# Kernel tuning notes

Hardware: AMD Instinct MI355X
Metric: run time of the kernel (lower is better)

Reference implementation:

```python
"""One layer of a hybrid decoder trunk with parallel head groups (Hymba-style).

Per layer (pre-RMSNorm everywhere, plain residual adds):
  x = x + 0.5 * SwiGLU_1(RMSNorm(x))                       # macaron half-step FFN (before mixing)
  h = RMSNorm(x)
  [attn_q|attn_k|attn_v|m_q|m_k|m_v|m_o|m_i|m_f] = h @ W_in  # ONE combined input projection
  y_A = differential attention (4 heads, NoPE, causal, 128-query blocks)
  y_B = mLSTM matrix memory (4 heads, causal conv on q/k, exp input gate,
        sigmoid forget gate, max stabiliser, chunkwise-parallel scan)
  x = x + concat(y_A, y_B) @ W_out                         # ONE output projection
  x = x + 0.5 * SwiGLU_2(RMSNorm(x))                       # macaron half-step FFN (after mixing)
out = RMSNorm_final(x)

Inputs: x (BATCH, SEQ, D_MODEL) float32 plus per-layer parameters stacked on a
leading DEPTH axis. Output: (BATCH, SEQ, D_MODEL).
"""
import math
import jax, jax.numpy as jnp
from jax import lax
import numpy as np

D_MODEL = 2048
BATCH = 1
SEQ = 16384
DEPTH = 1

D_MIX = D_MODEL
A_HEADS = 4
A_HEAD_DIM = 128
A_VDIM = 2 * A_HEAD_DIM
A_WIDTH = A_HEADS * A_VDIM
Q_BLOCK = 128
M_HEADS = 4
M_QK_DIM = 128
M_VDIM = 256
M_WIDTH = M_HEADS * M_VDIM
M_CHUNK = 128
CONV_K = 4
GATE_CAP = 15.0
D_FF = 256 * ((8 * D_MODEL // 3 + 255) // 256)
EPS = 1e-6

SPLIT_SIZES = [
    A_HEADS * 2 * A_HEAD_DIM,
    A_HEADS * 2 * A_HEAD_DIM,
    A_WIDTH,
    M_HEADS * M_QK_DIM,
    M_HEADS * M_QK_DIM,
    M_WIDTH,
    M_WIDTH,
    M_HEADS,
    M_HEADS,
]
N_IN = sum(SPLIT_SIZES)


def rmsnorm(x, g):
    x32 = x.astype(jnp.float32)
    y = x32 * lax.rsqrt(jnp.mean(x32 * x32, axis=-1, keepdims=True) + EPS)
    return (y * g.astype(jnp.float32)).astype(x.dtype)


def swiglu(h, w_gate, w_up, w_down):
    return (jax.nn.silu(h @ w_gate) * (h @ w_up)) @ w_down


def diff_attention(q, k, v, lam, head_gain, lam_init):
    B, S = q.shape[0], q.shape[1]
    nb = S // Q_BLOCK
    q = q * (A_HEAD_DIM ** -0.5)
    qb = q.reshape(B, nb, Q_BLOCK, A_HEADS, 2, A_HEAD_DIM).transpose(1, 0, 2, 3, 4, 5)
    kpos = jnp.arange(S)

    def block(args):
        qi, i = args
        s = jnp.einsum('bqhcd,bkhcd->bhcqk', qi, k).astype(jnp.float32)
        qpos = i * Q_BLOCK + jnp.arange(Q_BLOCK)
        mask = kpos[None, :] <= qpos[:, None]
        a = jax.nn.softmax(jnp.where(mask, s, -jnp.inf), axis=-1)
        w = a[:, :, 0] - lam * a[:, :, 1]
        return jnp.einsum('bhqk,bkhe->bqhe', w.astype(v.dtype), v)

    o = lax.map(block, (qb, jnp.arange(nb)))
    o = o.transpose(1, 0, 2, 3, 4).reshape(B, S, A_HEADS, A_VDIM)
    o = rmsnorm(o, head_gain) * (1.0 - lam_init)
    return o.reshape(B, S, A_WIDTH)


def causal_dwconv(x, w, b):
    y = lax.conv_general_dilated(
        x, w.astype(x.dtype), window_strides=(1,), padding=[(CONV_K - 1, 0)],
        dimension_numbers=('NWC', 'WIO', 'NWC'), feature_group_count=x.shape[-1])
    return y + b.astype(x.dtype)


def mlstm_chunkwise(q, k, v, i_pre, f_pre):
    B, S = q.shape[0], q.shape[1]
    nc = S // M_CHUNK
    L = M_CHUNK
    q = q.astype(jnp.float32) * (M_QK_DIM ** -0.5)
    k = k.astype(jnp.float32)
    v = v.astype(jnp.float32)

    def to_chunks(t):
        return t.reshape(B, nc, L, M_HEADS, t.shape[-1]).transpose(1, 0, 3, 2, 4)

    def gate_chunks(t):
        return t.reshape(B, nc, L, M_HEADS).transpose(1, 0, 3, 2)

    log_f = jax.nn.log_sigmoid(f_pre)
    xs = (to_chunks(q), to_chunks(k), to_chunks(v), gate_chunks(i_pre), gate_chunks(log_f))
    tri = jnp.tril(jnp.ones((L, L), dtype=bool))

    def step(carry, inp):
        C, n, m = carry
        qc, kc, vc, ig, lf = inp
        b = jnp.cumsum(lf, axis=-1)
        d_log = b[..., :, None] - b[..., None, :] + ig[..., None, :]
        d_log = jnp.where(tri, d_log, -jnp.inf)
        inter = b + m[..., None]
        m_t = jnp.maximum(inter, jnp.max(d_log, axis=-1))
        s_w = jnp.einsum('bhtd,bhsd->bhts', qc, kc) * jnp.exp(d_log - m_t[..., None])
        g = jnp.exp(inter - m_t)
        num = g[..., None] * jnp.einsum('bhtd,bhde->bhte', qc, C) + jnp.einsum('bhts,bhse->bhte', s_w, vc)
        den = g * jnp.einsum('bhtd,bhd->bht', qc, n) + jnp.sum(s_w, axis=-1)
        den = jnp.maximum(jnp.abs(den), jnp.exp(-m_t))
        h = num / den[..., None]
        b_last = b[..., -1]
        w_log = b_last[..., None] - b + ig
        m_new = jnp.maximum(b_last + m, jnp.max(w_log, axis=-1))
        ws = jnp.exp(w_log - m_new[..., None])
        g_state = jnp.exp(b_last + m - m_new)
        C_new = g_state[..., None, None] * C + jnp.einsum('bhs,bhsd,bhse->bhde', ws, kc, vc)
        n_new = g_state[..., None] * n + jnp.einsum('bhs,bhsd->bhd', ws, kc)
        return (C_new, n_new, m_new), h

    init = (jnp.zeros((B, M_HEADS, M_QK_DIM, M_VDIM), jnp.float32),
            jnp.zeros((B, M_HEADS, M_QK_DIM), jnp.float32),
            jnp.zeros((B, M_HEADS), jnp.float32))
    _, h = lax.scan(step, init, xs)
    return h.transpose(1, 0, 3, 2, 4).reshape(B, S, M_HEADS, M_VDIM)


def setup_inputs(seed: int = 0) -> dict:
    key = jax.random.key(seed)
    ks = jax.random.split(key, 24)
    f32 = jnp.float32

    def nrm(k, shape, scale):
        return jax.random.normal(k, shape, f32) * scale

    def gain(k, shape):
        return 1.0 + 0.02 * jax.random.normal(k, shape, f32)

    f_bias = jnp.linspace(3.0, 6.0, M_HEADS, dtype=f32)[None, :] + nrm(ks[13], (DEPTH, M_HEADS), 0.1)
    return {
        'x': nrm(ks[0], (BATCH, SEQ, D_MODEL), 1.0),
        'ffn1_norm': gain(ks[1], (DEPTH, D_MODEL)),
        'ffn1_w_gate': nrm(ks[2], (DEPTH, D_MODEL, D_FF), D_MODEL ** -0.5),
        'ffn1_w_up': nrm(ks[3], (DEPTH, D_MODEL, D_FF), D_MODEL ** -0.5),
        'ffn1_w_down': nrm(ks[4], (DEPTH, D_FF, D_MODEL), D_FF ** -0.5),
        'mix_norm': gain(ks[5], (DEPTH, D_MODEL)),
        'w_in': nrm(ks[6], (DEPTH, D_MODEL, N_IN), D_MODEL ** -0.5),
        'lam_q1': nrm(ks[7], (DEPTH, A_HEAD_DIM), 0.1),
        'lam_k1': nrm(ks[8], (DEPTH, A_HEAD_DIM), 0.1),
        'lam_q2': nrm(ks[9], (DEPTH, A_HEAD_DIM), 0.1),
        'lam_k2': nrm(ks[10], (DEPTH, A_HEAD_DIM), 0.1),
        'attn_head_norm': gain(ks[11], (DEPTH, A_HEADS, A_VDIM)),
        'conv_w': nrm(ks[12], (DEPTH, CONV_K, 1, 2 * M_HEADS * M_QK_DIM), CONV_K ** -0.5),
        'conv_b': nrm(ks[14], (DEPTH, 2 * M_HEADS * M_QK_DIM), 0.01),
        'b_igate': nrm(ks[15], (DEPTH, M_HEADS), 0.1),
        'b_fgate': f_bias,
        'mlstm_head_norm': gain(ks[16], (DEPTH, M_HEADS, M_VDIM)),
        'w_out': nrm(ks[17], (DEPTH, D_MIX, D_MODEL), D_MIX ** -0.5),
        'ffn2_norm': gain(ks[18], (DEPTH, D_MODEL)),
        'ffn2_w_gate': nrm(ks[19], (DEPTH, D_MODEL, D_FF), D_MODEL ** -0.5),
        'ffn2_w_up': nrm(ks[20], (DEPTH, D_MODEL, D_FF), D_MODEL ** -0.5),
        'ffn2_w_down': nrm(ks[21], (DEPTH, D_FF, D_MODEL), D_FF ** -0.5),
        'final_norm': gain(ks[22], (D_MODEL,)),
    }


def reference(x, ffn1_norm, ffn1_w_gate, ffn1_w_up, ffn1_w_down, mix_norm, w_in,
              lam_q1, lam_k1, lam_q2, lam_k2, attn_head_norm, conv_w, conv_b,
              b_igate, b_fgate, mlstm_head_norm, w_out, ffn2_norm, ffn2_w_gate,
              ffn2_w_up, ffn2_w_down, final_norm):
    B, S, _ = x.shape
    split_idx = list(np.cumsum(SPLIT_SIZES)[:-1])
    for l in range(DEPTH):
        x = x + 0.5 * swiglu(rmsnorm(x, ffn1_norm[l]), ffn1_w_gate[l], ffn1_w_up[l], ffn1_w_down[l])

        h = rmsnorm(x, mix_norm[l])
        a_q, a_k, a_v, m_q, m_k, m_v, m_o, m_i, m_f = jnp.split(h @ w_in[l], split_idx, axis=-1)

        lam_init = 0.8 - 0.6 * math.exp(-0.3 * l)
        lam = (jnp.exp(jnp.sum(lam_q1[l].astype(jnp.float32) * lam_k1[l].astype(jnp.float32)))
               - jnp.exp(jnp.sum(lam_q2[l].astype(jnp.float32) * lam_k2[l].astype(jnp.float32)))
               + lam_init)
        y_a = diff_attention(
            a_q.reshape(B, S, A_HEADS, 2, A_HEAD_DIM),
            a_k.reshape(B, S, A_HEADS, 2, A_HEAD_DIM),
            a_v.reshape(B, S, A_HEADS, A_VDIM),
            lam, attn_head_norm[l], lam_init)

        qk = jax.nn.silu(causal_dwconv(jnp.concatenate([m_q, m_k], axis=-1), conv_w[l], conv_b[l]))
        mq, mk = jnp.split(qk, 2, axis=-1)
        i_pre = m_i.astype(jnp.float32) + b_igate[l].astype(jnp.float32)
        f_pre = m_f.astype(jnp.float32) + b_fgate[l].astype(jnp.float32)
        i_pre = GATE_CAP * jnp.tanh(i_pre / GATE_CAP)
        f_pre = GATE_CAP * jnp.tanh(f_pre / GATE_CAP)
        hm = mlstm_chunkwise(
            mq.reshape(B, S, M_HEADS, M_QK_DIM),
            mk.reshape(B, S, M_HEADS, M_QK_DIM),
            m_v.reshape(B, S, M_HEADS, M_VDIM),
            i_pre, f_pre)
        hm = rmsnorm(hm, mlstm_head_norm[l]).reshape(B, S, M_WIDTH).astype(x.dtype)
        y_b = hm * jax.nn.sigmoid(m_o)

        x = x + jnp.concatenate([y_a, y_b], axis=-1) @ w_out[l]

        x = x + 0.5 * swiglu(rmsnorm(x, ffn2_norm[l]), ffn2_w_gate[l], ffn2_w_up[l], ffn2_w_down[l])
    return rmsnorm(x, final_norm)
```

## Files before the change

### kernel.hip

```cpp
#include <hip/hip_runtime.h>
#include <hip/hip_bf16.h>
#include <hip/hip_cooperative_groups.h>
#include <cstdio>
#include <cstdint>
namespace cg = cooperative_groups;

#ifndef MK_SPLIT
#define MK_SPLIT 0
#endif

namespace pg8 {
#define PG8_LAS __attribute__((address_space(3)))
typedef unsigned short bf16_t;
typedef short bf16x8 __attribute__((ext_vector_type(8)));
typedef float f32x4 __attribute__((ext_vector_type(4)));
typedef unsigned u32x4 __attribute__((ext_vector_type(4)));
constexpr int BM = 256, BK = 64, HALF = 128, HTB = HALF * BK * 2  , STAGE_BYTES = 8 * HTB, NXCD = 8, WGM = 8;

__host__ __device__ __forceinline__ int lds_byte(int r, int c) { const int st = (r >> 4) * 2 + (c >> 5), rr = r & 15, cc = c & 31, ob = rr * 64 + cc * 2; return st * 1024 + (ob ^ (((ob >> 9) & 1) << 5)); }
__host__ __device__ __forceinline__ void stage_rc(int b, int& R, int& C) { const int st = b / 1024, sb = b % 1024, swz = sb ^ (((sb >> 9) & 1) << 5); R = (st >> 1) * 16 + swz / 64; C = (st & 1) * 32 + (swz % 64) / 2; }
__host__ __device__ __forceinline__ int perm32(int rho) { const int n = rho >> 4, i = rho & 15; return 8 * (i >> 2) + 4 * n + (i & 3); }

struct Unit { int pm, pn; };
struct Gemm { const bf16_t* A; const bf16_t* Bt; int M, N, K; };
// ... 527 lines not shown
        if (64 * (T) + 32 * vh + 31 > qlo) { const int dq_ = qm - 64 * (T) - 32 * vh; \
            _Pragma("unroll") for (int r = 0; r < 16; ++r) { const int cc_ = (r & 3) + 8 * (r >> 2); if ((unsigned)(dq_ - cc_) >= 16384u) p[r] = -__builtin_inff(); } } \
        pmax_ = p[0]; \
        _Pragma("unroll") for (int r = 1; r < 16; ++r) pmax_ = fmaxf(pmax_, p[r]); \
        { auto rr_ = __builtin_amdgcn_permlane32_swap(__float_as_uint(pmax_), __float_as_uint(pmax_), false, false); pmax_ = fmaxf(__uint_as_float(rr_[0]), __uint_as_float(rr_[1])); } \
        if (hi == 0) XM[vh * 32 + r32] = pmax_; } while (0)
#define A5_SOFTMAX() do { \
        pmax_ = fmaxf(pmax_, XM[(vh ^ 1) * 32 + r32]); \
        float mn_; \
        if (__builtin_expect(__all((pmax_ - m_reg) * SCALE <= THR), 1)) { mn_ = m_reg; alpha_ = 1.f; } \
        else { mn_ = fmaxf(m_reg, pmax_); alpha_ = __builtin_amdgcn_exp2f((m_reg - mn_) * C2); m_reg = mn_; } \
        { const float mnL_ = -mn_ * C2; float ps_ = 0.f; \
          _Pragma("unroll") for (int r = 0; r < 16; ++r) { p[r] = __builtin_amdgcn_exp2f(fmaf(p[r], C2, mnL_)); ps_ += p[r]; } \
          auto rr_ = __builtin_amdgcn_permlane32_swap(__float_as_uint(ps_), __float_as_uint(ps_), false, false); ps_ = __uint_as_float(rr_[0]) + __uint_as_float(rr_[1]); \
          l_reg = l_reg * alpha_ + ps_; } \
        A4_PK(p, 0, pm0_); A4_PK(p, 8, pm1_); \
        *(bf16x8*)(X + vh * 2048 + lane * 16) = pm0_; *(bf16x8*)(X + vh * 2048 + 1024 + lane * 16) = pm1_; \
        if (hi == 0) AL[r32] = alpha_; } while (0)
    f32x16 p; float pmax_, alpha_ = 1.f; bf16x8 pm0_, pm1_;
    A4_LOAD(0); A4_VMW(); A4_WRITE(0); A6_LOADK(64); A4_VMW(); A6_WRITEK(1); A6_LOADV(64); if (2 < NT) A6_LOADK(128);
    __syncthreads();
    A5_QK(0, 0); A5_MAX(0);
    __syncthreads();
    A5_SOFTMAX();
    __syncthreads();
#define A6_STEP(t, B) do { \
        bf16x8 pa0, pa1, pa2, pa3; \
        { const bf16x8 po0_ = *(const bf16x8*)(X + (B) * 4096 + (vh ^ 1) * 2048 + lane * 16), po1_ = *(const bf16x8*)(X + (B) * 4096 + (vh ^ 1) * 2048 + 1024 + lane * 16); \
          if (vh == 0) { pa0 = pm0_; pa1 = pm1_; pa2 = po0_; pa3 = po1_; } else { pa0 = po0_; pa1 = po1_; pa2 = pm0_; pa3 = pm1_; } } \
        const float cand_ = fmaxf(pmax_, XM[(B) * 64 + (vh ^ 1) * 32 + r32]);                         \
        const bool more1_ = (t) + 1 < NT; \
        if (more1_) { A4_VMW(); A6_WRITEV((B) ^ 1); if ((t) + 2 < NT) A6_LOADV(((t) + 2) * 64); }     \
        if (more1_) A5_QK((t) + 1, (B) ^ 1); \
        pv_tile<2 * (B), false>(o, vb0, pa0, pa1, pa2, pa3, true); \
        if (!__all((cand_ - m_reg) * SCALE <= THR)) {                                      \
            const float mn_ = fmaxf(m_reg, cand_), al_ = __builtin_amdgcn_exp2f((m_reg - mn_) * C2); m_reg = mn_; l_reg *= al_; \
            if (hi == 0) AL[r32] = al_; asm volatile("s_waitcnt lgkmcnt(0)" ::: "memory"); \
            _Pragma("unroll") for (int d_ = 0; d_ < 4; ++d_) _Pragma("unroll") for (int r = 0; r < 16; ++r) o[d_][r] *= AL[crow(r, hi)]; } \
        if (more1_) { \
            if (64 * ((t) + 1) + 32 * vh + 31 > qlo) { const int dq_ = qm - 64 * ((t) + 1) - 32 * vh; \
                _Pragma("unroll") for (int r = 0; r < 16; ++r) { const int cc_ = (r & 3) + 8 * (r >> 2); if ((unsigned)(dq_ - cc_) >= 16384u) p[r] = -__builtin_inff(); } } \
            pmax_ = p[0]; \
            _Pragma("unroll") for (int r = 1; r < 16; ++r) pmax_ = fmaxf(pmax_, p[r]); \
            { auto rr_ = __builtin_amdgcn_permlane32_swap(__float_as_uint(pmax_), __float_as_uint(pmax_), false, false); pmax_ = fmaxf(__uint_as_float(rr_[0]), __uint_as_float(rr_[1])); } \
            { const float mnL_ = -m_reg * C2; float ps_ = 0.f; \
              _Pragma("unroll") for (int r = 0; r < 16; ++r) { p[r] = __builtin_amdgcn_exp2f(fmaf(p[r], C2, mnL_)); ps_ += p[r]; } \
              auto rr_ = __builtin_amdgcn_permlane32_swap(__float_as_uint(ps_), __float_as_uint(ps_), false, false); ps_ = __uint_as_float(rr_[0]) + __uint_as_float(rr_[1]); \
              l_reg += ps_; } \
            A4_PK(p, 0, pm0_); A4_PK(p, 8, pm1_); \
            *(bf16x8*)(X + ((B) ^ 1) * 4096 + vh * 2048 + lane * 16) = pm0_; *(bf16x8*)(X + ((B) ^ 1) * 4096 + vh * 2048 + 1024 + lane * 16) = pm1_; \
            if (hi == 0) XM[((B) ^ 1) * 64 + vh * 32 + r32] = pmax_; \
            if ((t) + 2 < NT) { A6_WRITEK(B); if ((t) + 3 < NT) A6_LOADK(((t) + 3) * 64); }     \
            __syncthreads(); } \
    } while (0)
    for (int t = 0; t < NT; t += 2) { A6_STEP(t, 0); A6_STEP(t + 1, 1); }
    __syncthreads();
    if (hi == 0) XL[vh * 32 + r32] = l_reg;
    __syncthreads();
    float rli[16];
#pragma unroll
    for (int r = 0; r < 16; ++r) rli[r] = __builtin_amdgcn_rcpf(XL[crow(r, hi)] + XL[32 + crow(r, hi)]);
    bf16* Ow = c.O + (size_t)(rg * 32) * LDO + vh * 128;
#pragma unroll
    for (int r = 0; r < 16; ++r) { const int orow = crow(r, hi);
#pragma unroll
        for (int d0 = 0; d0 < 4; ++d0) { const float v = o[d0][r] * rli[r]; const float vn = __shfl_xor(v, 1);
            if ((r32 & 1) == 0) *(unsigned*)(Ow + (size_t)orow * LDO + d0 * 32 + r32) = cvtpk(v, vn); } }
    __syncthreads();
#undef A4_G
#undef A4_LOAD
#undef A4_WRITE
#undef A4_VMW
#undef A4_PK
#undef A5_QK
#undef A5_MAX
#undef A5_SOFTMAX
#undef A6_STEP
#undef A6_WRITEK
#undef A6_LOADK
#undef A6_LOADV
#undef A6_WRITEV
}

}

constexpr int S_ = 16384, DM = 2048, FF = 5632, NIN = 6152, NINP = 6144, PLD = 3072;
constexpr int NWAVES = 8, NTHR = 512;
constexpr int C_MQ = 0, C_MK = 512, C_MV = 1024, C_MO = 2048;
constexpr size_t MiB = 1u << 20, KiB = 1u << 10;
constexpr size_t WS_ROWSS1 = 0, WS_ROWSS2 = 64 * KiB, WS_SC = 192 * KiB  , WS_DN = 256 * KiB, WS_GATES = 512 * KiB;
constexpr size_t WS_BAR = 128 * KiB;
constexpr size_t WS_WGU = 1 * MiB, WS_WD = 45 * MiB, WS_WIN = 67 * MiB, WS_WOUT = 92 * MiB;
constexpr size_t WS_XN = 100 * MiB;
constexpr size_t WS_BIG = 164 * MiB;
constexpr size_t WS_Y = 356 * MiB;
constexpr size_t WS_CT = 420 * MiB;
constexpr size_t WS_QC = 452 * MiB, WS_KC = 468 * MiB;
constexpr size_t WS_NST = 484 * MiB;
constexpr size_t WS_GW = 484 * MiB + 512 * KiB;
constexpr size_t WS_END = 485 * MiB;
constexpr int LDS_BYTES = 147456;

#define LAS __attribute__((address_space(3)))
typedef unsigned short bfu;
typedef unsigned v4u __attribute__((ext_vector_type(4)));
typedef unsigned v2u __attribute__((ext_vector_type(2)));
typedef float f32x4 __attribute__((ext_vector_type(4)));
typedef short bf16x8 __attribute__((ext_vector_type(8)));
#define MFMA16(a, b, c) __builtin_amdgcn_mfma_f32_16x16x32_bf16(a, b, c, 0, 0, 0)
#define LDS_WAIT() asm volatile("s_waitcnt lgkmcnt(0)" ::: "memory")
__device__ __forceinline__ unsigned f2bf(float f) { unsigned u = __builtin_bit_cast(unsigned, f); return (u + 0x7fffu + ((u >> 16) & 1u)) >> 16; }
__device__ __forceinline__ unsigned pk2(float lo, float hi) { return f2bf(lo) | (f2bf(hi) << 16); }
__device__ __forceinline__ float bf2f(unsigned b) { return __builtin_bit_cast(float, b << 16); }
__device__ __forceinline__ int mk_lane() { return (int)(__builtin_amdgcn_mbcnt_hi(~0u, __builtin_amdgcn_mbcnt_lo(~0u, 0u)) & 63u); }
__device__ __forceinline__ float wave_sum(float v) {
#pragma unroll
    for (int o = 1; o < 64; o <<= 1) v += __shfl_xor(v, o);
    return v;
}
__device__ __forceinline__ float silu(float x) { return x / (1.0f + __expf(-x)); }

__device__ __forceinline__ void cvt_item(const float* __restrict__ W, int ldw, int ncols, const float* __restrict__ gain, bfu* WT, int K, int dst_row0, int k0, int n0, LAS float* scr, int lane) {
    const int nq = (lane & 15) * 4, kr = lane >> 4, n = n0 + nq;
#pragma unroll 8
    for (int i = 0; i < 16; ++i) { const int kk = 4 * i + kr; f32x4 v = (f32x4){0.f, 0.f, 0.f, 0.f};
        if (n < ncols) v = *(const f32x4*)(W + (size_t)(k0 + kk) * ldw + n);
        if (gain) v = v * gain[k0 + kk];
        LAS float* d = scr + kk * 65 + nq; d[0] = v[0]; d[1] = v[1]; d[2] = v[2]; d[3] = v[3]; }
    LDS_WAIT(); asm volatile("" ::: "memory");
    const int c = lane & 7;
#pragma unroll
    for (int j = 0; j < 8; ++j) { const int nn = (lane >> 3) + 8 * j; const LAS float* s = scr + (8 * c) * 65 + nn;
        v4u o; o.x = pk2(s[0 * 65], s[1 * 65]); o.y = pk2(s[2 * 65], s[3 * 65]); o.z = pk2(s[4 * 65], s[5 * 65]); o.w = pk2(s[6 * 65], s[7 * 65]);
        *(v4u*)(WT + (size_t)(dst_row0 + nn) * K + k0 + 8 * c) = o; }
    LDS_WAIT(); asm volatile("" ::: "memory");
}
__device__ __forceinline__ void cvt_ffn_item(int it, const float* wg, const float* wu, const float* wd, const float* gain, bfu* Wgu, bfu* Wd, LAS float* scr, int lane) {
    if (it < 2 * 2816) { const int up = it >= 2816; const int r = up ? it - 2816 : it; const int kb = r / 88, nb = r % 88, n0 = nb * 64;
        cvt_item(up ? wu : wg, FF, FF, gain, Wgu, DM, 256 * (n0 >> 7) + (n0 & 127) + (up ? 128 : 0), kb * 64, n0, scr, lane); }
    else { const int r = it - 2 * 2816; const int kb = r / 32, nb = r % 32; cvt_item(wd, DM, DM, nullptr, Wd, FF, nb * 64, kb * 64, nb * 64, scr, lane); }
}

constexpr int GWP = 4112;
__device__ __forceinline__ void gates_rows(LAS unsigned char* lds, const bfu* __restrict__ XB, const float* __restrict__ rowss, const float* __restrict__ b_i, const float* __restrict__ b_f, float* GATES, int rb, int wave, int lane) {
    const int fr = lane & 15, fq = lane >> 4, rg = wave & 3, kh = wave >> 2;
    const LAS unsigned char* wl = lds + 16384;
    const bfu* xp = XB + (size_t)(rb * 64 + rg * 16 + fr) * DM + kh * 1024 + 8 * fq;
    f32x4 acc = (f32x4){0.f, 0.f, 0.f, 0.f};
    for (int k0 = 0; k0 < 32; k0 += 16) {
        bf16x8 xa[16];
#pragma unroll
        for (int ks = 0; ks < 16; ++ks) xa[ks] = *(const bf16x8*)(xp + (k0 + ks) * 32);
#pragma unroll
        for (int ks = 0; ks < 16; ++ks) { const bf16x8 wb = *(const LAS bf16x8*)(wl + fr * GWP + (kh * 1024 + (k0 + ks) * 32 + 8 * fq) * 2); acc = MFMA16(xa[ks], wb, acc); }
    }
    LAS f32x4* red = (LAS f32x4*)lds;
    if (kh == 1) red[rg * 64 + lane] = acc;
    __syncthreads();
    if (kh == 0 && fr < 8) {
        const f32x4 o = red[rg * 64 + lane]; const float bias = fr < 4 ? b_i[fr] : b_f[fr - 4];
#pragma unroll
        for (int j = 0; j < 4; ++j) { const int row = rb * 64 + rg * 16 + 4 * fq + j;
            const float pre = (acc[j] + o[j]) / sqrtf(rowss[row] * (1.0f / DM) + 1e-6f) + bias; const float capped = 15.0f * tanhf(pre * (1.0f / 15.0f));
            GATES[(size_t)row * 8 + fr] = fr < 4 ? capped : -log1pf(expf(-capped)); }
    }
    __syncthreads();
// ... 234 lines not shown
#pragma unroll
    for (int ks = 0; ks < 4; ++ks) { const bf16x8 pa = *(const LAS bf16x8*)(Ks + (16 * wid + fr) * MP + (32 * ks + 8 * fq) * 2);
#pragma unroll
        for (int nt = 0; nt < 16; ++nt) { const bf16x8 b = *(const LAS bf16x8*)(BUF + (16 * nt + fr) * MP + (32 * ks + 8 * fq) * 2); num[nt] = MFMA16(pa, b, num[nt]); if ((nt & 3) == 3) __builtin_amdgcn_sched_barrier(0); } }
    float ssq[4];
#pragma unroll
    for (int j = 0; j < 4; ++j) { const float rd = 1.0f / den[j]; float s = 0.f;
#pragma unroll
        for (int nt = 0; nt < 16; ++nt) { const float v = num[nt][j] * rd; num[nt][j] = v; s += v * v; }
        s += __shfl_xor(s, 1); s += __shfl_xor(s, 2); s += __shfl_xor(s, 4); s += __shfl_xor(s, 8); ssq[j] = 1.0f / sqrtf(s * (1.0f / 256.0f) + 1e-6f); }
    __syncthreads();
    LAS float* HS = (LAS float*)(lds + 4096);
#pragma unroll
    for (int nt = 0; nt < 16; ++nt)
#pragma unroll
        for (int j = 0; j < 4; ++j) HS[(16 * wid + 4 * fq + j) * 260 + 16 * nt + fr] = num[nt][j] * ssq[j];
    __syncthreads();
    for (int task = tid; task < 4096; task += NTHR) {
        const int r = task >> 5, c8 = (task & 31) * 8; const size_t row = (size_t)(row0 + r);
        const f32x4 h0 = *(const LAS f32x4*)(HS + r * 260 + c8), h1 = *(const LAS f32x4*)(HS + r * 260 + c8 + 4);
        const f32x4 g0 = *(const f32x4*)(hgain + h * 256 + c8), g1 = *(const f32x4*)(hgain + h * 256 + c8 + 4);
        const v4u mo = *(const v4u*)(PROJ + row * PLD + C_MO + h * 256 + c8);
        v4u o;
        o.x = pk2(h0[0] * g0[0] / (1.0f + __expf(-bf2f(mo.x & 0xffffu))), h0[1] * g0[1] / (1.0f + __expf(-bf2f(mo.x >> 16))));
        o.y = pk2(h0[2] * g0[2] / (1.0f + __expf(-bf2f(mo.y & 0xffffu))), h0[3] * g0[3] / (1.0f + __expf(-bf2f(mo.y >> 16))));
        o.z = pk2(h1[0] * g1[0] / (1.0f + __expf(-bf2f(mo.z & 0xffffu))), h1[1] * g1[1] / (1.0f + __expf(-bf2f(mo.z >> 16))));
        o.w = pk2(h1[2] * g1[2] / (1.0f + __expf(-bf2f(mo.w & 0xffffu))), h1[3] * g1[3] / (1.0f + __expf(-bf2f(mo.w >> 16))));
        *(v4u*)(Y + row * DM + 1024 + h * 256 + c8) = o;
    }
    __syncthreads();
}

__device__ __forceinline__ att::BlockRef<att::bf16, att::bf16> att_ref(int i, int pass, const bfu* PROJ, bfu* OATT) {
    int ph, x;
    if (gridDim.x == 256) { ph = ((i >> 8) & 1) * 8 + (blockIdx.x & 7); x = blockIdx.x >> 3; }
    else { ph = (i >> 5) & 15; x = i & 31; }
    const int qb = pass ? 63 - x : x, h = ph >> 2, c = (ph >> 1) & 1, vh = ph & 1;
    att::BlockRef<att::bf16, att::bf16> r;
    constexpr size_t MSZ = (size_t)16384 * 128;
    r.Q = (const att::bf16*)(PROJ + (size_t)(2 * h + c) * MSZ + (size_t)qb * 256 * 128);
    r.K = (const att::bf16*)(PROJ + (size_t)(8 + 2 * h + c) * MSZ);
    r.V = (const att::bf16*)(PROJ + (size_t)(16 + 2 * h + vh) * MSZ);
    r.O = (att::bf16*)(OATT + (size_t)qb * 256 * 2048 + h * 512 + c * 256 + vh * 128);
    r.P0 = qb * 256;
    return r;
}
__device__ __forceinline__ void attn_phase(char* lds, const bfu* PROJ, bfu* OATT, const int TOTAL, const int mk_wave) {
    using namespace att;
    int i = blockIdx.x; if (i >= TOTAL) return;
    int pass = 0;
    BlockRef<bf16, bf16> cur = att_ref(i, 0, PROJ, OATT);
    Seam<bf16> S;
    causal_swa_prime<bf16, bf16>(cur, S_, lds, S, mk_wave);
    for (;;) {
        const bool more_pass = pass == 0, more_item = i + (int)gridDim.x < TOTAL, last = !more_pass && !more_item;
        int in_ = i, passn = pass + 1;
        if (!more_pass) { passn = 0; in_ = more_item ? i + (int)gridDim.x : i; }
        const BlockRef<bf16, bf16> nxt = last ? cur : att_ref(in_, passn, PROJ, OATT);
        causal_swa_block<bf16, bf16>(cur, nxt, S_, S_, lds, S, mk_wave);
        if (last) break;
        cur = nxt; i = in_; pass = passn;
    }
}

#ifndef ATTN2
#define ATTN2 5
#endif
__device__ __forceinline__ att::A2Ref att2_ref(int i, int pass, const bfu* PROJ, bfu* OATT) {
    int hc, x;
    if (gridDim.x == 256) { hc = blockIdx.x & 7; x = ((i >> 8) & 1) * 32 + (blockIdx.x >> 3); }
    else { hc = (i >> 6) & 7; x = i & 63; }
    const int qb = pass ? 127 - x : x, h = hc >> 1, c = hc & 1;
    constexpr size_t MSZ = (size_t)16384 * 128;
    att::A2Ref r;
    r.Q = (const att::bf16*)(PROJ + (size_t)(2 * h + c) * MSZ + (size_t)qb * 128 * 128);
    r.K = (const att::bf16*)(PROJ + (size_t)(8 + 2 * h + c) * MSZ);
    r.V0 = (const att::bf16*)(PROJ + (size_t)(16 + 2 * h) * MSZ); r.V1 = (const att::bf16*)(PROJ + (size_t)(16 + 2 * h + 1) * MSZ);
    r.O = (att::bf16*)(OATT + (size_t)qb * 128 * 2048 + h * 512 + c * 256);
    r.P0 = qb * 128;
    return r;
}
__device__ __forceinline__ void attn2_phase(char* lds, const bfu* PROJ, bfu* OATT, const int TOTAL, const int mk_wave) {
    for (int i = blockIdx.x; i < TOTAL; i += gridDim.x)
        for (int pass = 0; pass < 2; ++pass) { const att::A2Ref r = att2_ref(i, pass, PROJ, OATT); att::attn6_block(r, lds, mk_wave); }
}

__global__ void __launch_bounds__(NTHR, 2) mega_fwd(Args args) {
    extern __shared__ __attribute__((aligned(16))) unsigned char lds_raw[];
    LAS unsigned char* lds = (LAS unsigned char*)lds_raw;
    const int wave = __builtin_amdgcn_readfirstlane((int)threadIdx.x >> 6);
    const int G = gridDim.x, gw = blockIdx.x * NWAVES + wave, NGW = G * NWAVES;
#define AS4 __attribute__((address_space(4)))
#define PH_BEGIN int koff_ = 0; asm volatile("" : "+s"(koff_)); const AS4 char* kp_ = (const AS4 char*)__builtin_amdgcn_kernarg_segment_ptr() + koff_; \
    unsigned char* ws = *(unsigned char* const AS4*)(kp_ + 192); float* out = *(float* const AS4*)(kp_ + 184); (void)out; (void)ws; const int lane = mk_lane(), tid = wave * 64 + lane; (void)tid; (void)lane;
#define KIN(i) (*(const float* const AS4*)(kp_ + 8 * (i)))
#define Wgu ((bfu*)(ws + WS_WGU))
#define Wd ((bfu*)(ws + WS_WD))
#define Win ((bfu*)(ws + WS_WIN))
#define Wout ((bfu*)(ws + WS_WOUT))
#define XN ((bfu*)(ws + WS_XN))
#define BIG ((bfu*)(ws + WS_BIG))
#define Y ((bfu*)(ws + WS_Y))
#define CT ((bfu*)(ws + WS_CT))
#define QC ((bfu*)(ws + WS_QC))
#define KC ((bfu*)(ws + WS_KC))
#define NST ((float*)(ws + WS_NST))
#define rowss1 ((float*)(ws + WS_ROWSS1))
#define rowss2 ((float*)(ws + WS_ROWSS2))
#define SC ((float*)(ws + WS_SC))
#define DN ((float*)(ws + WS_DN))
#define GATES ((float*)(ws + WS_GATES))
#define DELTA ((float*)(ws + WS_XN))
#define OATT ((bfu*)(ws + WS_XN))
#define PROJM (BIG + (size_t)24 * 16384 * 128)
    const int lo = args.ph_lo, hi = args.ph_hi;
    if (hi - lo > 1) {
        if (wave == 0 && mk_lane() == 0) { volatile LAS unsigned* st = (volatile LAS unsigned*)(lds + LDS_BYTES - 64); st[0] = 0u; st[1] = 0u;
            (void)xb_add(&((unsigned*)(args.ws + WS_BAR))[XB_XCNT(xb_xcc_id())], 1u); }
        __syncthreads();
    }
#ifndef PHMASK
#define PHMASK 0xfff
#endif
#define IN(k) (((PHMASK >> (k)) & 1) && lo <= (k) && (k) < hi)
#ifndef PROBE_MASK
#define PROBE_MASK 0
#endif
#define NREP(k) (((PROBE_MASK >> (k)) & 1) ? 2 : 1)
#define STAGGER_DELAY(N) do { const int sn_ = (int)((blockIdx.x >> 3) & 3) * (N); for (int sd_ = 0; sd_ < sn_; ++sd_) __builtin_amdgcn_s_sleep(85); } while (0)
#define SYNC(k) do { if (IN(k) && IN((k) + 1)) { if (lo < 0) cg::this_grid().sync();     \
        { int kb_ = 0; asm volatile("" : "+s"(kb_)); unsigned char* wsb_ = *(unsigned char* const AS4*)((const AS4 char*)__builtin_amdgcn_kernarg_segment_ptr() + kb_ + 192); \
               xcd_barrier((unsigned*)(wsb_ + WS_BAR), (volatile LAS unsigned*)(lds + LDS_BYTES - 64), wave == 0 && mk_lane() == 0); \
               if ((PROBE_MASK >> 14) & 1) xcd_barrier((unsigned*)(wsb_ + WS_BAR), (volatile LAS unsigned*)(lds + LDS_BYTES - 64), wave == 0 && mk_lane() == 0); } } } while (0)

    if (IN(0)) for (int rep_ = 0; rep_ < NREP(0); ++rep_) { PH_BEGIN
        const float* x = KIN(0);
        LAS float* scr = (LAS float*)(lds + wave * 16640);
        constexpr int I_FFN = 3 * 2816, I_IN = 32 * 96, I_OUT = 32 * 32;
        for (int it = gw; it < I_FFN + I_IN + I_OUT; it += NGW) {
            if (it < I_FFN) cvt_ffn_item(it, KIN(2), KIN(3), KIN(4), KIN(1), Wgu, Wd, scr, lane);
            else if (it < I_FFN + I_IN) { const int r = it - I_FFN, kb = r / 96, nb = r % 96; cvt_item(KIN(6), NIN, NIN, KIN(5), Win, DM, nb * 64, kb * 64, nb * 64, scr, lane); }
            else { const int r = it - I_FFN - I_IN, kb = r / 32, nb = r % 32; cvt_item(KIN(17), DM, DM, nullptr, Wout, DM, nb * 64, kb * 64, nb * 64, scr, lane); }
        }
        for (int m = gw; m < S_; m += NGW) {
            const f32x4* xr = (const f32x4*)(x + (size_t)m * DM) + lane; f32x4 v[8]; float s = 0.f;
#pragma unroll
            for (int j = 0; j < 8; ++j) { v[j] = xr[64 * j]; s += (v[j][0] * v[j][0] + v[j][1] * v[j][1]) + (v[j][2] * v[j][2] + v[j][3] * v[j][3]); }
            const float rs = 1.0f / sqrtf(wave_sum(s) * (1.0f / DM) + 1e-6f);
            v2u* o8 = (v2u*)(XN + (size_t)m * DM) + lane;
#pragma unroll
            for (int j = 0; j < 8; ++j) { v2u w; w.x = pk2(v[j][0] * rs, v[j][1] * rs); w.y = pk2(v[j][2] * rs, v[j][3] * rs); o8[64 * j] = w; }
        }
        for (int i = blockIdx.x * NTHR + tid; i < 2 * S_; i += G * NTHR) rowss1[i] = 0.f;
        for (int k = blockIdx.x * NTHR + tid; k < DM + 8; k += G * NTHR) {
            unsigned char* gwp = ws + WS_GW; f32x4 w0 = (f32x4){0.f, 0.f, 0.f, 0.f}, w1 = w0;
            if (k < DM) { const float gk = KIN(5)[k]; w0 = *(const f32x4*)(KIN(6) + (size_t)k * NIN + 6144) * gk; w1 = *(const f32x4*)(KIN(6) + (size_t)k * NIN + 6148) * gk; }
#pragma unroll
            for (int j = 0; j < 4; ++j) { *(unsigned short*)(gwp + j * GWP + k * 2) = (unsigned short)f2bf(w0[j]); *(unsigned short*)(gwp + (4 + j) * GWP + k * 2) = (unsigned short)f2bf(w1[j]);
                *(unsigned short*)(gwp + (8 + j) * GWP + k * 2) = 0; *(unsigned short*)(gwp + (12 + j) * GWP + k * 2) = 0; }
        }
    }
    SYNC(0);
    if (IN(1)) { PH_BEGIN
        pg8::Gemm g{XN, Wgu, S_, 2 * FF, DM}; pg8::StaticOrder So; So.init(S_, 2 * FF, G, (int)blockIdx.x);
        pg8::EpiSwiGLU E{BIG, FF, nullptr, 0.f};
        STAGGER_DELAY(1); for (int rep_ = 0; rep_ < NREP(1); ++rep_) pg8::gemm_phase<pg8::EpiSwiGLU, pg8::StaticOrder, true, true>(lds, g, So, E, wave);
    }
// ... 116 lines not shown
```

Measured before the change: 3.944 ms.

## Stream attention K/V tiles into LDS with direct global-to-LDS loads

```diff
diff --git a/kernel.hip b/kernel.hip
--- a/kernel.hip
+++ b/kernel.hip
@@ -633,6 +633,115 @@
 #undef A6_WRITEV
 }
 
+__device__ __forceinline__ void attn9_block(const A2Ref& c, char* lds, __attribute__((address_space(3))) unsigned char* ldsl, const int mk_wave) {
+    int lane_ = (int)(__builtin_amdgcn_mbcnt_hi(~0u, __builtin_amdgcn_mbcnt_lo(~0u, 0u)) & 63u); asm volatile("" : "+v"(lane_));
+    const int lane = lane_ & 63, wid = mk_wave & 7, tid = wid * 64 + lane, r32 = lane & 31, hi = lane >> 5, rg = wid & 3, vh = wid >> 2;
+    char* V_lds = lds + A2_V; char* K_lds = lds + A2_K; char* X = lds + A2_X + rg * A6_XS;
+    float* XM = (float*)(X + 8192); float* XL = XM + 128; float* AL = (float*)(lds + A2_X + 4 * A6_XS + wid * 128);
+    const int NT = (c.P0 + 127) / 64 + 1;
+    const int qlo = c.P0 + rg * 32, qm = qlo + r32 - 4 * hi;
+    const int oL = wid * 1024 + lane * 16;
+    const int rowK = oL >> 8; const unsigned gK = (unsigned)(rowK * 256 + ((oL & 255) ^ ((rowK & 7) << 4)));
+    const int stV = oL >> 9, eV = (oL & 511) >> 1, kkV = (stV >> 2) * 8 + (eV >> 5), kV = (kkV & ~0xC) | ((kkV & 4) << 1) | ((kkV & 8) >> 1);
+    const unsigned gV = (unsigned)(kV * 256 + ((stV & 3) * 32 + (eV & 31)) * 2);
+    const int vb0 = (int)(uintptr_t)V_lds + vh * SHM_V + v_rd_base(lane);
+    bf16x8 qr[8];
+#pragma unroll
+    for (int d0 = 0; d0 < 8; ++d0) qr[d0] = load8<bf16>(c.Q + (size_t)(rg * 32 + r32) * 128 + d0 * 16 + hi * 8);
+    float m_reg = -1e30f, l_reg = 0.f; f32x16 o[4] = {};
+    constexpr float C2 = 1.4426950408889634f * SCALE;
+#define A9_DMA(gbase, kb, goff, loff) do { \
+        __builtin_amdgcn_global_load_lds((const unsigned*)((const char*)((gbase) + (size_t)(kb) * 128) + (goff)), (__attribute__((address_space(3))) unsigned*)(ldsl + (loff) + wid * 1024), 16, 0, 0); \
+        __builtin_amdgcn_global_load_lds((const unsigned*)((const char*)((gbase) + (size_t)((kb) + 32) * 128) + (goff)), (__attribute__((address_space(3))) unsigned*)(ldsl + (loff) + 8192 + wid * 1024), 16, 0, 0); } while (0)
+#define A9_DMAK(kb, buf) A9_DMA(c.K, kb, gK, A2_K + (buf) * SHM_K)
+#define A9_DMAV(kb, buf) do { A9_DMA(c.V0, kb, gV, A2_V + (buf) * 2 * SHM_V); A9_DMA(c.V1, kb, gV, A2_V + (buf) * 2 * SHM_V + SHM_V); } while (0)
+#define A4_VMW() asm volatile("s_waitcnt vmcnt(0)" ::: "memory")
+#define A4_PK(P, B_, OUT) do { unsigned a0_ = cvtpk(P[B_+0], P[B_+1]), a1_ = cvtpk(P[B_+2], P[B_+3]), b0_ = cvtpk(P[B_+4], P[B_+5]), b1_ = cvtpk(P[B_+6], P[B_+7]); \
+        auto r0_ = __builtin_amdgcn_permlane32_swap(a0_, b0_, false, false); auto r1_ = __builtin_amdgcn_permlane32_swap(a1_, b1_, false, false); \
+        u32x4 w_ = {r0_[0], r1_[0], r0_[1], r1_[1]}; OUT = *reinterpret_cast<bf16x8*>(&w_); } while (0)
+#define A5_QK(T, KB) do { p = f32x16{}; \
+        { const char* kb_[4]; \
+          _Pragma("unroll") for (int dd = 0; dd < 4; ++dd) kb_[dd] = K_lds + (KB) * SHM_K + vh * (32 * 256) + KSWZ(r32, (dd * 16 + hi * 8) * 2); \
+          _Pragma("unroll") for (int d0 = 0; d0 < 8; ++d0) { const bf16x8 b_ = *reinterpret_cast<const bf16x8*>(kb_[d0 & 3] + (d0 >> 2) * 128); p = __builtin_amdgcn_mfma_f32_32x32x16_bf16(b_, qr[d0], p, 0, 0, 0); } } } while (0)
+#define A5_MAX(T) do { \
+        if (64 * (T) + 32 * vh + 31 > qlo) { const int dq_ = qm - 64 * (T) - 32 * vh; \
+            _Pragma("unroll") for (int r = 0; r < 16; ++r) { const int cc_ = (r & 3) + 8 * (r >> 2); if ((unsigned)(dq_ - cc_) >= 16384u) p[r] = -__builtin_inff(); } } \
+        pmax_ = p[0]; \
+        _Pragma("unroll") for (int r = 1; r < 16; ++r) pmax_ = fmaxf(pmax_, p[r]); \
+        { auto rr_ = __builtin_amdgcn_permlane32_swap(__float_as_uint(pmax_), __float_as_uint(pmax_), false, false); pmax_ = fmaxf(__uint_as_float(rr_[0]), __uint_as_float(rr_[1])); } \
+        if (hi == 0) XM[vh * 32 + r32] = pmax_; } while (0)
+#define A5_SOFTMAX() do { \
+        pmax_ = fmaxf(pmax_, XM[(vh ^ 1) * 32 + r32]); \
+        float mn_; \
+        if (__builtin_expect(__all((pmax_ - m_reg) * SCALE <= THR), 1)) { mn_ = m_reg; alpha_ = 1.f; } \
+        else { mn_ = fmaxf(m_reg, pmax_); alpha_ = __builtin_amdgcn_exp2f((m_reg - mn_) * C2); m_reg = mn_; } \
+        { const float mnL_ = -mn_ * C2; float ps_ = 0.f; \
+          _Pragma("unroll") for (int r = 0; r < 16; ++r) { p[r] = __builtin_amdgcn_exp2f(fmaf(p[r], C2, mnL_)); ps_ += p[r]; } \
+          auto rr_ = __builtin_amdgcn_permlane32_swap(__float_as_uint(ps_), __float_as_uint(ps_), false, false); ps_ = __uint_as_float(rr_[0]) + __uint_as_float(rr_[1]); \
+          l_reg = l_reg * alpha_ + ps_; } \
+        A4_PK(p, 0, pm0_); A4_PK(p, 8, pm1_); \
+        *(bf16x8*)(X + vh * 2048 + lane * 16) = pm0_; *(bf16x8*)(X + vh * 2048 + 1024 + lane * 16) = pm1_; \
+        if (hi == 0) AL[r32] = alpha_; } while (0)
+    f32x16 p; float pmax_, alpha_ = 1.f; bf16x8 pm0_, pm1_;
+    A9_DMAK(0, 0); A9_DMAK(64, 1); A9_DMAV(0, 0); A4_VMW();
+    __syncthreads();
+    A5_QK(0, 0); A5_MAX(0);
+    __syncthreads();
+    A5_SOFTMAX();
+    __syncthreads();
+#define A6_STEP(t, B) do { \
+        bf16x8 pa0, pa1, pa2, pa3; \
+        { const bf16x8 po0_ = *(const bf16x8*)(X + (B) * 4096 + (vh ^ 1) * 2048 + lane * 16), po1_ = *(const bf16x8*)(X + (B) * 4096 + (vh ^ 1) * 2048 + 1024 + lane * 16); \
+          if (vh == 0) { pa0 = pm0_; pa1 = pm1_; pa2 = po0_; pa3 = po1_; } else { pa0 = po0_; pa1 = po1_; pa2 = pm0_; pa3 = pm1_; } } \
+        const float cand_ = fmaxf(pmax_, XM[(B) * 64 + (vh ^ 1) * 32 + r32]);                         \
+        const bool more1_ = (t) + 1 < NT; \
+        if (more1_) { A9_DMAV(((t) + 1) * 64, (B) ^ 1); if ((t) + 2 < NT) A9_DMAK(((t) + 2) * 64, B); }     \
+        if (more1_) A5_QK((t) + 1, (B) ^ 1); \
+        pv_tile<2 * (B), false>(o, vb0, pa0, pa1, pa2, pa3, true); \
+        if (!__all((cand_ - m_reg) * SCALE <= THR)) {                                      \
+            const float mn_ = fmaxf(m_reg, cand_), al_ = __builtin_amdgcn_exp2f((m_reg - mn_) * C2); m_reg = mn_; l_reg *= al_; \
+            if (hi == 0) AL[r32] = al_; asm volatile("s_waitcnt lgkmcnt(0)" ::: "memory"); \
+            _Pragma("unroll") for (int d_ = 0; d_ < 4; ++d_) _Pragma("unroll") for (int r = 0; r < 16; ++r) o[d_][r] *= AL[crow(r, hi)]; } \
+        if (more1_) { \
+            if (64 * ((t) + 1) + 32 * vh + 31 > qlo) { const int dq_ = qm - 64 * ((t) + 1) - 32 * vh; \
+                _Pragma("unroll") for (int r = 0; r < 16; ++r) { const int cc_ = (r & 3) + 8 * (r >> 2); if ((unsigned)(dq_ - cc_) >= 16384u) p[r] = -__builtin_inff(); } } \
+            pmax_ = p[0]; \
+            _Pragma("unroll") for (int r = 1; r < 16; ++r) pmax_ = fmaxf(pmax_, p[r]); \
+            { auto rr_ = __builtin_amdgcn_permlane32_swap(__float_as_uint(pmax_), __float_as_uint(pmax_), false, false); pmax_ = fmaxf(__uint_as_float(rr_[0]), __uint_as_float(rr_[1])); } \
+            { const float mnL_ = -m_reg * C2; float ps_ = 0.f; \
+              _Pragma("unroll") for (int r = 0; r < 16; ++r) { p[r] = __builtin_amdgcn_exp2f(fmaf(p[r], C2, mnL_)); ps_ += p[r]; } \
+              auto rr_ = __builtin_amdgcn_permlane32_swap(__float_as_uint(ps_), __float_as_uint(ps_), false, false); ps_ = __uint_as_float(rr_[0]) + __uint_as_float(rr_[1]); \
+              l_reg += ps_; } \
+            A4_PK(p, 0, pm0_); A4_PK(p, 8, pm1_); \
+            *(bf16x8*)(X + ((B) ^ 1) * 4096 + vh * 2048 + lane * 16) = pm0_; *(bf16x8*)(X + ((B) ^ 1) * 4096 + vh * 2048 + 1024 + lane * 16) = pm1_; \
+            if (hi == 0) XM[((B) ^ 1) * 64 + vh * 32 + r32] = pmax_; \
+            A4_VMW(); __syncthreads(); }     \
+    } while (0)
+    for (int t = 0; t < NT; t += 2) { A6_STEP(t, 0); A6_STEP(t + 1, 1); }
+    __syncthreads();
+    if (hi == 0) XL[vh * 32 + r32] = l_reg;
+    __syncthreads();
+    float rli[16];
+#pragma unroll
+    for (int r = 0; r < 16; ++r) rli[r] = __builtin_amdgcn_rcpf(XL[crow(r, hi)] + XL[32 + crow(r, hi)]);
+    bf16* Ow = c.O + (size_t)(rg * 32) * LDO + vh * 128;
+#pragma unroll
+    for (int r = 0; r < 16; ++r) { const int orow = crow(r, hi);
+#pragma unroll
+        for (int d0 = 0; d0 < 4; ++d0) { const float v = o[d0][r] * rli[r]; const float vn = __shfl_xor(v, 1);
+            if ((r32 & 1) == 0) *(unsigned*)(Ow + (size_t)orow * LDO + d0 * 32 + r32) = cvtpk(v, vn); } }
+    __syncthreads();
+#undef A4_VMW
+#undef A9_DMA
+#undef A9_DMAK
+#undef A9_DMAV
+#undef A4_PK
+#undef A5_QK
+#undef A5_MAX
+#undef A5_SOFTMAX
+#undef A6_STEP
+}
+
 }
 
 constexpr int S_ = 16384, DM = 2048, FF = 5632, NIN = 6152, NINP = 6144, PLD = 3072;
@@ -1033,7 +1142,7 @@
 }
 __device__ __forceinline__ void attn2_phase(char* lds, const bfu* PROJ, bfu* OATT, const int TOTAL, const int mk_wave) {
     for (int i = blockIdx.x; i < TOTAL; i += gridDim.x)
-        for (int pass = 0; pass < 2; ++pass) { const att::A2Ref r = att2_ref(i, pass, PROJ, OATT); att::attn6_block(r, lds, mk_wave); }
+        for (int pass = 0; pass < 2; ++pass) { const att::A2Ref r = att2_ref(i, pass, PROJ, OATT); att::attn9_block(r, lds, (__attribute__((address_space(3))) unsigned char*)lds, mk_wave); }
 }
 
 __global__ void __launch_bounds__(NTHR, 2) mega_fwd(Args args) {
```

After: 3.902 ms. No clear change (-1.1%).
